# Performance work log

Measured on AMD Instinct MI355X. Metric: run time of the kernel, lower is better.

The kernel has to match this reference:

```python
"""Hybrid bidirectional encoder trunk (DEPTH layers) applied to two request groups with the same weights.

Inputs:
  x_prompt   (BATCH, SEQ, D_MODEL)          x_sample   (DEC_BATCH, DEC_SEQ, D_MODEL)
  mem_prompt (BATCH, N_MEM, D_MODEL)        mem_sample (DEC_BATCH, N_MEM, D_MODEL)
  plus the shared parameter arrays.
Outputs: (y_prompt (BATCH, SEQ, D_MODEL), y_sample (DEC_BATCH, DEC_SEQ, D_MODEL)).

Even layers: [short gated conv | sliding-window GQA with sink | memory cross-attn] head groups.
Odd layers:  [axial-rotary GQA | differential attention | memory cross-attn] head groups.
Each layer: pre-RMSNorm -> one combined input projection (branch inputs + SiLU gate path)
-> branches -> concat -> * silu(gate) -> one output projection -> residual add.
"""
import math
import jax, jax.numpy as jnp
from jax import lax
import numpy as np

D_MODEL = 1024
BATCH = 8
SEQ = 8192
DEPTH = 4
DEC_BATCH = 8
DEC_SEQ = 4096

HEAD_DIM = 64
CONV_WIDTH = D_MODEL // 2
CONV_K = 3
SWA_HEADS = D_MODEL // 128
SWA_KV_HEADS = SWA_HEADS // 4
WINDOW = 128
AX_HEADS = D_MODEL // 128
AX_KV_HEADS = AX_HEADS // 4
DIFF_HEADS = D_MODEL // 256
MEM_HEADS = 4
N_MEM = 256
GRID_W = 64
Q_BLOCK = 128
ROPE_THETA = 10000.0
EPS = 1e-6
NEG = -1e30

SWA_Q = SWA_HEADS * HEAD_DIM
SWA_KV = SWA_KV_HEADS * HEAD_DIM
AX_Q = AX_HEADS * HEAD_DIM
AX_KV = AX_KV_HEADS * HEAD_DIM
DIFF_QK = 2 * DIFF_HEADS * HEAD_DIM
DIFF_V = DIFF_HEADS * 2 * HEAD_DIM
MEM_WIDTH = MEM_HEADS * HEAD_DIM
MIX_WIDTH = CONV_WIDTH + SWA_Q + MEM_WIDTH
EVEN_SPLITS = (CONV_WIDTH, CONV_WIDTH, CONV_WIDTH, SWA_Q, SWA_KV, SWA_KV, MEM_WIDTH, MIX_WIDTH)
ODD_SPLITS = (AX_Q, AX_KV, AX_KV, DIFF_QK, DIFF_QK, DIFF_V, MEM_WIDTH, MIX_WIDTH)
IN_WIDTH = sum(EVEN_SPLITS)
N_EVEN = (DEPTH + 1) // 2
N_ODD = DEPTH // 2


def rms_norm(x, g):
    xf = x.astype(jnp.float32)
    y = xf * lax.rsqrt(jnp.mean(xf * xf, axis=-1, keepdims=True) + EPS)
    return (y * g.astype(jnp.float32)).astype(x.dtype)


def heads(t, n):
    return t.reshape(t.shape[:-1] + (n, t.shape[-1] // n))


def split_cols(u, sizes):
    idx = [int(i) for i in np.cumsum(sizes)[:-1]]
    return jnp.split(u, idx, axis=-1)


def rope_angles(pos, dim):
    inv = ROPE_THETA ** (-jnp.arange(0, dim, 2, dtype=jnp.float32) / dim)
    return pos.astype(jnp.float32)[:, None] * inv[None, :]


def apply_rope(x, ang):
    cos = jnp.cos(ang)[None, :, None, :].astype(x.dtype)
    sin = jnp.sin(ang)[None, :, None, :].astype(x.dtype)
    x1, x2 = jnp.split(x, 2, axis=-1)
    return jnp.concatenate([x1 * cos - x2 * sin, x2 * cos + x1 * sin], axis=-1)


def axial_rope(x, row_ang, col_ang):
    half = HEAD_DIM // 2
    return jnp.concatenate([apply_rope(x[..., :half], row_ang),
                            apply_rope(x[..., half:], col_ang)], axis=-1)


def sweep_query_blocks(fn, q):
    b, s = q.shape[:2]
    nb = s // Q_BLOCK
    qb = jnp.moveaxis(q.reshape((b, nb, Q_BLOCK) + q.shape[2:]), 1, 0)
    out = jnp.moveaxis(lax.map(fn, qb), 0, 1)
    return out.reshape((b, s) + out.shape[3:])


def short_conv(gb, gc, hc, w):
    inner = gc * hc
    p = jnp.pad(inner, ((0, 0), (1, 1), (0, 0)))
    conv = p[:, :-2] * w[0] + p[:, 1:-1] * w[1] + p[:, 2:] * w[2]
    return gb * conv


def window_attention(q, k, v, sink):
    b, s, h, d = q.shape
    hkv = k.shape[2]
    g = h // hkv
    nb = s // WINDOW
    qb = q.reshape(b, nb, WINDOW, hkv, g, d)

    def band(t):
        tp = jnp.pad(t.reshape(b, nb, WINDOW, hkv, d), ((0, 0), (1, 1), (0, 0), (0, 0), (0, 0)))
        return jnp.concatenate([tp[:, :-2], tp[:, 1:-1], tp[:, 2:]], axis=2)

    kb, vb = band(k), band(v)
    sc = jnp.einsum('bnqkgd,bnjkd->bnkgqj', qb, kb, preferred_element_type=jnp.float32) * (d ** -0.5)
    blk = jnp.arange(nb)[:, None, None]
    qpos = blk * WINDOW + jnp.arange(WINDOW)[None, :, None]
    kpos = (blk - 1) * WINDOW + jnp.arange(3 * WINDOW)[None, None, :]
    mask = (jnp.abs(qpos - kpos) <= WINDOW) & (kpos >= 0) & (kpos < s)
    sc = jnp.where(mask[None, :, None, None], sc, NEG)
    sink_l = jnp.broadcast_to(sink.astype(jnp.float32).reshape(1, 1, hkv, g, 1, 1), sc.shape[:-1] + (1,))
    p = jax.nn.softmax(jnp.concatenate([sc, sink_l], axis=-1), axis=-1)[..., :-1]
    o = jnp.einsum('bnkgqj,bnjkd->bnqkgd', p.astype(v.dtype), vb)
    return o.reshape(b, s, h * d)


def dense_gqa(q, k, v):
    b, s, h, d = q.shape
    hkv = k.shape[2]
    g = h // hkv
    scale = d ** -0.5

    def block(qi):
        sc = jnp.einsum('bqkgd,bskd->bkgqs', qi, k, preferred_element_type=jnp.float32) * scale
        p = jax.nn.softmax(sc, axis=-1).astype(v.dtype)
        return jnp.einsum('bkgqs,bskd->bqkgd', p, v)

    o = sweep_query_blocks(block, q.reshape(b, s, hkv, g, d))
    return o.reshape(b, s, h * d)


def diff_attention(q, k, v, lam_vec, subln_g, layer):
    b, s, h2, d = q.shape
    h = h2 // 2
    lambda_init = 0.8 - 0.6 * math.exp(-0.3 * layer)
    lv = lam_vec.astype(jnp.float32)
    lam = jnp.exp(jnp.sum(lv[0] * lv[1])) - jnp.exp(jnp.sum(lv[2] * lv[3])) + lambda_init
    scale = d ** -0.5

    def block(qi):
        sc = jnp.einsum('bqhd,bshd->bhqs', qi, k, preferred_element_type=jnp.float32) * scale
        p = jax.nn.softmax(sc, axis=-1).reshape(b, h, 2, qi.shape[1], s)
        a = p[:, :, 0] - lam * p[:, :, 1]
        return jnp.einsum('bhqs,bshe->bqhe', a.astype(v.dtype), v)

    o = sweep_query_blocks(block, q)
    o = rms_norm(o, subln_g) * (1.0 - lambda_init)
    return o.reshape(b, s, h * 2 * d)


def memory_attention(q, mk, mv):
    b, s, hm, d = q.shape
    sc = jnp.einsum('bqhd,bmhd->bhqm', q, mk, preferred_element_type=jnp.float32) * (d ** -0.5)
    p = jax.nn.softmax(sc, axis=-1).astype(mv.dtype)
    return jnp.einsum('bhqm,bmhd->bqhd', p, mv).reshape(b, s, hm * d)


def trunk(x, mem, norm_g, w_in, w_out, mem_norm_g, w_mem_kv, mem_qk_g, conv_w, swa_qk_g,
          swa_sink, ax_qk_g, diff_qk_g, diff_lambda, diff_subln_g):
    b, s, _ = x.shape
    rows = s // GRID_W
    ang_1d = rope_angles(jnp.arange(s), HEAD_DIM)
    row_ang = rope_angles(jnp.repeat(jnp.arange(rows), GRID_W), HEAD_DIM // 2)
    col_ang = rope_angles(jnp.tile(jnp.arange(GRID_W), rows), HEAD_DIM // 2)
    for l in range(DEPTH):
        h = rms_norm(x, norm_g[l])
        u = h @ w_in[l]
        mkv = rms_norm(mem, mem_norm_g[l]) @ w_mem_kv[l]
        mk, mv = jnp.split(mkv, 2, axis=-1)
        mk = rms_norm(heads(mk, MEM_HEADS), mem_qk_g[l, 1])
        mv = heads(mv, MEM_HEADS)
        if l % 2 == 0:
            e = l // 2
            gb, gc, hc, q, k, v, mq, z = split_cols(u, EVEN_SPLITS)
            y1 = short_conv(gb, gc, hc, conv_w[e])
            q = apply_rope(rms_norm(heads(q, SWA_HEADS), swa_qk_g[e, 0]), ang_1d)
            k = apply_rope(rms_norm(heads(k, SWA_KV_HEADS), swa_qk_g[e, 1]), ang_1d)
            y2 = window_attention(q, k, heads(v, SWA_KV_HEADS), swa_sink[e])
        else:
            o = l // 2
            q, k, v, dq, dk, dv, mq, z = split_cols(u, ODD_SPLITS)
            q = axial_rope(rms_norm(heads(q, AX_HEADS), ax_qk_g[o, 0]), row_ang, col_ang)
            k = axial_rope(rms_norm(heads(k, AX_KV_HEADS), ax_qk_g[o, 1]), row_ang, col_ang)
            y1 = dense_gqa(q, k, heads(v, AX_KV_HEADS))
            dq = apply_rope(rms_norm(heads(dq, 2 * DIFF_HEADS), diff_qk_g[o, 0]), ang_1d)
            dk = apply_rope(rms_norm(heads(dk, 2 * DIFF_HEADS), diff_qk_g[o, 1]), ang_1d)
            y2 = diff_attention(dq, dk, heads(dv, DIFF_HEADS), diff_lambda[o], diff_subln_g[o], l)
        mq = rms_norm(heads(mq, MEM_HEADS), mem_qk_g[l, 0])
        ym = memory_attention(mq, mk, mv)
        y = jnp.concatenate([y1, y2, ym], axis=-1)
        x = x + (y * jax.nn.silu(z)) @ w_out[l]
    return x


def setup_inputs(seed: int = 0) -> dict:
    key = jax.random.key(seed)
    ks = jax.random.split(key, 18)
    f32 = jnp.float32
    nrm = lambda k, shp, sc: jax.random.normal(k, shp, f32) * sc
    gain = lambda k, shp: 1.0 + 0.02 * jax.random.normal(k, shp, f32)
    return {
        'x_prompt': nrm(ks[0], (BATCH, SEQ, D_MODEL), 1.0),
        'x_sample': nrm(ks[1], (DEC_BATCH, DEC_SEQ, D_MODEL), 1.0),
        'mem_prompt': nrm(ks[2], (BATCH, N_MEM, D_MODEL), 1.0),
        'mem_sample': nrm(ks[3], (DEC_BATCH, N_MEM, D_MODEL), 1.0),
        'norm_g': gain(ks[4], (DEPTH, D_MODEL)),
        'w_in': nrm(ks[5], (DEPTH, D_MODEL, IN_WIDTH), D_MODEL ** -0.5),
        'w_out': nrm(ks[6], (DEPTH, MIX_WIDTH, D_MODEL), MIX_WIDTH ** -0.5),
        'mem_norm_g': gain(ks[7], (DEPTH, D_MODEL)),
        'w_mem_kv': nrm(ks[8], (DEPTH, D_MODEL, 2 * MEM_WIDTH), D_MODEL ** -0.5),
        'mem_qk_g': gain(ks[9], (DEPTH, 2, HEAD_DIM)),
        'conv_w': nrm(ks[10], (N_EVEN, CONV_K, CONV_WIDTH), CONV_K ** -0.5),
        'swa_qk_g': gain(ks[11], (N_EVEN, 2, HEAD_DIM)),
        'swa_sink': nrm(ks[12], (N_EVEN, SWA_HEADS), 0.5),
        'ax_qk_g': gain(ks[13], (N_ODD, 2, HEAD_DIM)),
        'diff_qk_g': gain(ks[14], (N_ODD, 2, HEAD_DIM)),
        'diff_lambda': nrm(ks[15], (N_ODD, 4, HEAD_DIM), 0.1),
        'diff_subln_g': gain(ks[16], (N_ODD, 2 * HEAD_DIM)),
    }


def reference(x_prompt, x_sample, mem_prompt, mem_sample, norm_g, w_in, w_out, mem_norm_g,
              w_mem_kv, mem_qk_g, conv_w, swa_qk_g, swa_sink, ax_qk_g, diff_qk_g,
              diff_lambda, diff_subln_g):
    y_prompt = trunk(x_prompt, mem_prompt, norm_g, w_in, w_out, mem_norm_g, w_mem_kv, mem_qk_g,
                     conv_w, swa_qk_g, swa_sink, ax_qk_g, diff_qk_g, diff_lambda, diff_subln_g)
    y_sample = trunk(x_sample, mem_sample, norm_g, w_in, w_out, mem_norm_g, w_mem_kv, mem_qk_g,
                     conv_w, swa_qk_g, swa_sink, ax_qk_g, diff_qk_g, diff_lambda, diff_subln_g)
    return (y_prompt, y_sample)
```

## Files before the change

kernel.hip:

```cpp
#include <hip/hip_runtime.h>
#include <hip/hip_cooperative_groups.h>
#include <cstdint>
#include <cstdio>
namespace cg = cooperative_groups;

#ifndef MULTI_LAUNCH
#define MULTI_LAUNCH 0
#endif

#ifndef PROBE_ODD
#define PROBE_ODD 0
#endif
#ifndef PROBE_EVEN
#define PROBE_EVEN 0
#endif
#ifndef PROBE_GIN
#define PROBE_GIN 0
#endif
#define DI __device__ __forceinline__
#define LAS __attribute__((address_space(3)))
typedef unsigned short bf16_t;
typedef short bf16x8 __attribute__((ext_vector_type(8)));
typedef short s16x4 __attribute__((ext_vector_type(4)));
typedef float f32x16 __attribute__((ext_vector_type(16)));
typedef float f32x4 __attribute__((ext_vector_type(4)));
typedef unsigned u32x4 __attribute__((ext_vector_type(4)));
typedef unsigned u32x2 __attribute__((ext_vector_type(2)));

constexpr int NTOK = 98304, NTOKP = 65536, UW = 3840, DM = 1024, MIXW = 1280;
constexpr int NTHREADS = 512;
constexpr int AT = 256;
constexpr int LDS_BYTES = 131072;
constexpr float EPSF = 1e-6f;
constexpr float LOG2E = 1.4426950408889634f;
constexpr int NPHASE = 16;

struct Params {
  const float *xp, *xs, *memp, *mems, *norm_g, *w_in, *w_out, *mem_norm_g, *w_mem_kv, *mem_qk_g, *conv_w, *swa_qk_g,
      *swa_sink, *ax_qk_g, *diff_qk_g, *diff_lambda, *diff_subln_g;
  float* out;
  bf16_t *u, *xb, *wt_in, *wt_out, *wt_mem, *memb, *memkv;
  float *rstd, *rstd_mem, *tab1c, *tab1s, *tabac, *tabas, *lam;
  int phase_lo, phase_hi, probe, pad_;
};

typedef __bf16 bf16x2_t __attribute__((ext_vector_type(2)));
typedef float f32x2 __attribute__((ext_vector_type(2)));
DI unsigned cvtpk(float lo, float hi) { f32x2 v = {lo, hi}; bf16x2_t b = __builtin_convertvector(v, bf16x2_t); return __builtin_bit_cast(unsigned, b); }
DI float bf2f(unsigned short b) { return __uint_as_float(((unsigned)b) << 16); }
DI float bflo(unsigned w) { return __uint_as_float(w << 16); }
DI float bfhi(unsigned w) { return __uint_as_float(w & 0xffff0000u); }
DI int ltid() { int t; asm volatile("v_mov_b32 %0, %1" : "=v"(t) : "v"(threadIdx.x)); return t; }
DI int crow(int i, int h) { return (i & 3) + 8 * (i >> 2) + 4 * h; }
DI float swapmax(float v) { auto rr = __builtin_amdgcn_permlane32_swap(__float_as_uint(v), __float_as_uint(v), false, false); return fmaxf(__uint_as_float(rr[0]), __uint_as_float(rr[1])); }
DI float swapsum(float v) { auto rr = __builtin_amdgcn_permlane32_swap(__float_as_uint(v), __float_as_uint(v), false, false); return __uint_as_float(rr[0]) + __uint_as_float(rr[1]); }
// ... 6 lines not shown
  else { int tt = t - NTOKP; S = 4096; seq0 = NTOKP + (tt & ~4095); pos = tt & 4095; sq = 8 + (tt >> 12); }
}

DI void transpose_tile(char* lds, const float* src, const float* g, bf16_t* dst, int K, int N, int k0, int n0) {
  float* tile = (float*)lds;
  const int tid = ltid(), a = tid >> 6, b = tid & 63;
#pragma unroll 4
  for (int i = 0; i < 8; ++i) { int kk = i * 8 + a; float v = src[(size_t)(k0 + kk) * N + n0 + b]; if (g) v *= g[k0 + kk]; tile[kk * 65 + b] = v; }
  __syncthreads();
#pragma unroll 4
  for (int i = 0; i < 8; ++i) { int nn = i * 8 + a; float v = tile[b * 65 + nn]; dst[(size_t)(n0 + nn) * K + k0 + b] = (bf16_t)(cvtpk(v, v) & 0xffffu); }
  __syncthreads();
}

DI void norm_rows(const float* src, bf16_t* dst, float* rstd, int row_begin, int row_end, int gw, int nw) {
  const int lane = ltid() & 63;
  for (int row = row_begin + gw; row < row_end; row += nw) {
    const float* s = src + (size_t)(row - row_begin) * DM; bf16_t* d = dst + (size_t)row * DM;
    f32x4 v[4]; float ss = 0.f;
#pragma unroll
    for (int j = 0; j < 4; ++j) { v[j] = *(const f32x4*)(s + (lane + 64 * j) * 4); ss += v[j][0] * v[j][0] + v[j][1] * v[j][1] + v[j][2] * v[j][2] + v[j][3] * v[j][3]; }
#pragma unroll
    for (int o = 32; o > 0; o >>= 1) ss += shx(ss, lane, o);
#pragma unroll
    for (int j = 0; j < 4; ++j) { u32x2 w; w.x = cvtpk(v[j][0], v[j][1]); w.y = cvtpk(v[j][2], v[j][3]); *(u32x2*)(d + (lane + 64 * j) * 4) = w; }
    if (lane == 0) rstd[row] = rsqrtf(ss * (1.f / DM) + EPSF);
  }
}

DI void phase_prep(char* lds, const Params& p) {
  const int T_IN = 4 * 16 * 60, T_OUT = 4 * 20 * 16, T_MEM = 4 * 16 * 8;
  for (int t = blockIdx.x; t < T_IN + T_OUT + T_MEM; t += gridDim.x) {
    if (t < T_IN) { int l = t / 960, r = t % 960, kt = r / 60, nt = r % 60;
      transpose_tile(lds, p.w_in + (size_t)l * DM * UW, p.norm_g + l * DM, p.wt_in + (size_t)l * UW * DM, DM, UW, kt * 64, nt * 64); }
    else if (t < T_IN + T_OUT) { int tt = t - T_IN; int l = tt / 320, r = tt % 320, kt = r / 16, nt = r % 16;
      transpose_tile(lds, p.w_out + (size_t)l * MIXW * DM, nullptr, p.wt_out + (size_t)l * DM * MIXW, MIXW, DM, kt * 64, nt * 64); }
    else { int tt = t - T_IN - T_OUT; int l = tt / 128, r = tt % 128, kt = r / 8, nt = r % 8;
      transpose_tile(lds, p.w_mem_kv + (size_t)l * DM * 512, p.mem_norm_g + l * DM, p.wt_mem + (size_t)l * 512 * DM, DM, 512, kt * 64, nt * 64); }
  }
  const int gw = blockIdx.x * 8 + (ltid() >> 6), nw = gridDim.x * 8;
  norm_rows(p.memp, p.memb, p.rstd_mem, 0, 2048, gw, nw);
  norm_rows(p.mems, p.memb, p.rstd_mem, 2048, 4096, gw, nw);
  norm_rows(p.xp, p.xb, p.rstd, 0, NTOKP, gw, nw);
  norm_rows(p.xs, p.xb, p.rstd, NTOKP, NTOK, gw, nw);
  const int gt = blockIdx.x * NTHREADS + ltid(), nt_ = gridDim.x * NTHREADS;
  for (int i = gt; i < 8192 * 32; i += nt_) { int pos = i >> 5, f = i & 31; float inv = powf(10000.f, -(float)(2 * f) / 64.f); float ang = (float)pos * inv; p.tab1c[i] = cosf(ang); p.tab1s[i] = sinf(ang); }
  for (int i = gt; i < 128 * 16; i += nt_) { int pos = i >> 4, f = i & 15; float inv = powf(10000.f, -(float)(2 * f) / 32.f); float ang = (float)pos * inv; p.tabac[i] = cosf(ang); p.tabas[i] = sinf(ang); }
  if (blockIdx.x == 0 && ltid() < 64) {
    const int lane = ltid();
    for (int o = 0; o < 2; ++o) {
      const float* lv = p.diff_lambda + o * 256;
      float a = lv[lane] * lv[64 + lane], b = lv[128 + lane] * lv[192 + lane];
#pragma unroll
      for (int s = 32; s > 0; s >>= 1) { a += shx(a, lane, s); b += shx(b, lane, s); }
      float li = 0.8f - 0.6f * expf(-0.3f * (float)(2 * o + 1));
      if (lane == 0) { p.lam[o * 2] = expf(a) - expf(b) + li; p.lam[o * 2 + 1] = 1.f - li; }
      float g0 = fabsf(p.ax_qk_g[o * 128 + lane]), g1 = fabsf(p.ax_qk_g[o * 128 + 64 + lane]);
      float g2 = fabsf(p.diff_qk_g[o * 128 + lane]), g3 = fabsf(p.diff_qk_g[o * 128 + 64 + lane]);
#pragma unroll
      for (int s = 32; s > 0; s >>= 1) { g0 = fmaxf(g0, shx(g0, lane, s)); g1 = fmaxf(g1, shx(g1, lane, s)); g2 = fmaxf(g2, shx(g2, lane, s)); g3 = fmaxf(g3, shx(g3, lane, s)); }
      if (lane == 0) { p.lam[8 + o * 2] = 8.f * g0 * g1 * 1.02f * LOG2E; p.lam[8 + o * 2 + 1] = 8.f * g2 * g3 * 1.02f * LOG2E; }
    }
  }
}

struct GemmDesc { const bf16_t* A; const bf16_t* Bt; int lda, K, mtiles, ntiles, remap, seg2; };
enum { EPI_IN = 0, EPI_MEM = 1, EPI_OUT = 2 };

DI void head_store(f32x16 v0, f32x16 v1, float rs, int mode, const float* gain, const Params& p, int pos, bf16_t* orow, int h) {
  v0 *= rs; v1 *= rs;
  if (mode) {
    float ss = 0.f;
#pragma unroll
    for (int i = 0; i < 16; ++i) ss += v0[i] * v0[i] + v1[i] * v1[i];
    ss = swapsum(ss);
    const float inv = rsqrtf(ss * (1.f / 64.f) + EPSF);
#pragma unroll
    for (int g4 = 0; g4 < 4; ++g4) {
      const f32x4 ga = *(const f32x4*)(gain + 8 * g4 + 4 * h), gb = *(const f32x4*)(gain + 32 + 8 * g4 + 4 * h);
#pragma unroll
      for (int j = 0; j < 4; ++j) { v0[4 * g4 + j] *= inv * ga[j]; v1[4 * g4 + j] *= inv * gb[j]; }
    }
    if (mode == 2) {
#pragma unroll
      for (int g4 = 0; g4 < 4; ++g4) {
        const f32x4 c = *(const f32x4*)(p.tab1c + pos * 32 + 8 * g4 + 4 * h), s = *(const f32x4*)(p.tab1s + pos * 32 + 8 * g4 + 4 * h);
#pragma unroll
        for (int j = 0; j < 4; ++j) { const int i = 4 * g4 + j; const float x1 = v0[i], x2 = v1[i]; v0[i] = x1 * c[j] - x2 * s[j]; v1[i] = x2 * c[j] + x1 * s[j]; }
      }
    } else if (mode == 3) {
      const int row = pos >> 6, col = pos & 63;
#pragma unroll
      for (int g4 = 0; g4 < 2; ++g4) {
        const f32x4 c0 = *(const f32x4*)(p.tabac + row * 16 + 8 * g4 + 4 * h), s0 = *(const f32x4*)(p.tabas + row * 16 + 8 * g4 + 4 * h);
        const f32x4 c1 = *(const f32x4*)(p.tabac + col * 16 + 8 * g4 + 4 * h), s1 = *(const f32x4*)(p.tabas + col * 16 + 8 * g4 + 4 * h);
#pragma unroll
        for (int j = 0; j < 4; ++j) { const int i = 4 * g4 + j;
          float x1 = v0[i], x2 = v0[i + 8]; v0[i] = x1 * c0[j] - x2 * s0[j]; v0[i + 8] = x2 * c0[j] + x1 * s0[j];
          x1 = v1[i]; x2 = v1[i + 8]; v1[i] = x1 * c1[j] - x2 * s1[j]; v1[i + 8] = x2 * c1[j] + x1 * s1[j]; }
      }
    }
  }
#pragma unroll
  for (int g4 = 0; g4 < 4; ++g4) {
    u32x2 w0, w1; w0.x = cvtpk(v0[4 * g4], v0[4 * g4 + 1]); w0.y = cvtpk(v0[4 * g4 + 2], v0[4 * g4 + 3]);
    w1.x = cvtpk(v1[4 * g4], v1[4 * g4 + 1]); w1.y = cvtpk(v1[4 * g4 + 2], v1[4 * g4 + 3]);
    *(u32x2*)(orow + 8 * g4 + 4 * h) = w0; *(u32x2*)(orow + 32 + 8 * g4 + 4 * h) = w1;
  }
}

DI int in_mode(const Params& p, int layer, int n_h, const float*& gain) {
  int mode = 0; gain = p.mem_qk_g;
  if ((layer & 1) == 0) { const int e = layer >> 1;
    if (n_h >= 1536 && n_h < 2048) { mode = 2; gain = p.swa_qk_g + (e * 2) * 64; }
    else if (n_h >= 2048 && n_h < 2176) { mode = 2; gain = p.swa_qk_g + (e * 2 + 1) * 64; }
    else if (n_h >= 2304 && n_h < 2560) { mode = 1; gain = p.mem_qk_g + (layer * 2) * 64; }
  } else { const int o = layer >> 1;
    if (n_h < 512) { mode = 3; gain = p.ax_qk_g + (o * 2) * 64; }
    else if (n_h < 640) { mode = 3; gain = p.ax_qk_g + (o * 2 + 1) * 64; }
    else if (n_h >= 768 && n_h < 1280) { mode = 2; gain = p.diff_qk_g + (o * 2) * 64; }
    else if (n_h >= 1280 && n_h < 1792) { mode = 2; gain = p.diff_qk_g + (o * 2 + 1) * 64; }
    else if (n_h >= 2304 && n_h < 2560) { mode = 1; gain = p.mem_qk_g + (layer * 2) * 64; }
  }
  return mode;
}

template <int EPI>
DI void gemm_phase(char* lds, const Params& p, const GemmDesc g, int layer) {
  const int tid = ltid(), lane = tid & 63, wid = tid >> 6, wm = wid >> 1, wn = wid & 1, r = lane & 31, h = lane >> 5;
  const int srow = tid >> 3, sch = tid & 7;
// ... 36 lines not shown
        for (int i = 0; i < 16; ++i) acc[a][b][i] = 0.f;
    for (int kt = 0; kt < nk; kt += 2) {
      const bool last = kt + 2 >= nk;
      G_LOAD(Ag, Bg, kt + 1, ra0, rb0);
      __builtin_amdgcn_sched_barrier(0);
      G_COMPUTE(0);
      G_WRITE(1, ra0, rb0);
      __syncthreads();
      if (!last) G_LOAD(Ag, Bg, kt + 2, ra0, rb0); else if (has_next) G_LOAD(Agn, Bgn, 0, ra0, rb0);
      __builtin_amdgcn_sched_barrier(0);
      G_COMPUTE(1);
      if (!last || has_next) G_WRITE(0, ra0, rb0);
      __syncthreads();
    }
    const int n_w = nt * 256 + wn * 128;
    if (EPI == EPI_IN) {
#pragma unroll
      for (int hu = 0; hu < 2; ++hu) {
        const int n_h = n_w + 64 * hu; const float* gain; const int mode = in_mode(p, layer, n_h, gain);
#pragma unroll
        for (int mi = 0; mi < 2; ++mi) {
          const int t = mt * 256 + wm * 64 + mi * 32 + r;
          int S, seq0, pos, sq; tok_info(t, S, seq0, pos, sq);
          head_store(acc[mi][2 * hu], acc[mi][2 * hu + 1], p.rstd[t], mode, gain, p, pos, p.u + (size_t)t * UW + n_h, h);
        }
      }
    } else if (EPI == EPI_MEM) {
#pragma unroll
      for (int hu = 0; hu < 2; ++hu) {
        const int n_h = n_w + 64 * hu, l = n_h >> 9, c = n_h & 511;
        const int mode = c < 256 ? 1 : 0; const float* gain = p.mem_qk_g + (l * 2 + 1) * 64;
#pragma unroll
        for (int mi = 0; mi < 2; ++mi) {
          const int row = mt * 256 + wm * 64 + mi * 32 + r;
          head_store(acc[mi][2 * hu], acc[mi][2 * hu + 1], p.rstd_mem[row], mode, gain, p, 0, p.memkv + (size_t)row * 2048 + n_h, h);
        }
      }
    } else {
#pragma unroll
      for (int mi = 0; mi < 2; ++mi) {
        const int t = mt * 256 + wm * 64 + mi * 32 + r;
        const float* xin = layer == 0 ? (t < NTOKP ? p.xp + (size_t)t * DM : p.xs + (size_t)(t - NTOKP) * DM) : p.out + (size_t)t * DM;
        float* xo = p.out + (size_t)t * DM;
#pragma unroll
        for (int ni = 0; ni < 4; ++ni)
#pragma unroll
          for (int g4 = 0; g4 < 4; ++g4) {
            const int n = n_w + ni * 32 + 8 * g4 + 4 * h;
            f32x4 xv = *(const f32x4*)(xin + n);
#pragma unroll
            for (int j = 0; j < 4; ++j) xv[j] += acc[mi][ni][4 * g4 + j];
            *(f32x4*)(xo + n) = xv;
          }
      }
    }
    if (!has_next) break;
    q = qn; mt = mtn; nt = ntn; Ag = Agn; Bg = Bgn;
  }
#undef G_TILE
#undef G_LOAD
#undef G_WRITE
#undef G_COMPUTE
}

enum { AM_PLAIN = 0, AM_SWA = 1, AM_DIFF = 2 };
struct AttnJob {
  const bf16_t* q;
  const bf16_t* k[2];
  const bf16_t* v;
  int ldk, ldv;
  int tile_lo, tile_hi;
  float m_init, l_init;
  int qpos0;
  bf16_t* o;
  const bf16_t* z;
  float lam, oscale;
  const float* subg;
  int dry;
};

template <int DV, int NK, int MODE, bool FIXM, int GRP>
DI void attn_job(char* lds_wg, const AttnJob& J) {
  constexpr int NDV = DV / 32;
  constexpr float C = 0.125f * LOG2E;
  const int tid_wg = ltid(), tid = tid_wg & (AT - 1), lane = tid & 63, wid = tid >> 6, r = lane & 31, h = lane >> 5;
  char* lds = lds_wg + GRP * 65536;
  const int kstream = (NK == 2) ? (wid & 1) : 0;
  bf16x8 qf[4];
  const bf16_t* qrow = J.q + (size_t)r * UW + 8 * h;
#pragma unroll
  for (int ds = 0; ds < 4; ++ds) qf[ds] = *(const bf16x8*)(qrow + 16 * ds);
  f32x16 O[NDV];
#pragma unroll
  for (int d = 0; d < NDV; ++d)
#pragma unroll
    for (int i = 0; i < 16; ++i) O[d][i] = 0.f;
  float m = J.m_init, l = (h == 0) ? J.l_init : 0.f;
  f32x16 Osum;
#pragma unroll
  for (int i = 0; i < 16; ++i) Osum[i] = 0.f;
  const bf16x8 ones = {0x3F80, 0x3F80, 0x3F80, 0x3F80, 0x3F80, 0x3F80, 0x3F80, 0x3F80};
  const int ksrow = tid >> 3, ksch = tid & 7;
// ... 99 lines not shown
      if (it + 2 < nt) A_LOAD(J.tile_lo + it + 2, rk0, rv0);
      compute(0, J.tile_lo + it);
      A_WRITE(1, rk1, rv1);
      __syncthreads();
      if (it + 3 < nt) A_LOAD(J.tile_lo + it + 3, rk1, rv1);
      compute(1, J.tile_lo + it + 1);
      if (it + 2 < nt) A_WRITE(0, rk0, rv0);
      __syncthreads();
    } else {
      compute(0, J.tile_lo + it);
      __builtin_amdgcn_sched_barrier(0);
      A_LOAD(J.tile_lo + it + 1, rk0, rv0); A_WRITE(1, rk0, rv0);
      __syncthreads();
      compute(1, J.tile_lo + it + 1);
      __builtin_amdgcn_sched_barrier(0);
      if (it + 2 < nt) { A_LOAD(J.tile_lo + it + 2, rk0, rv0); A_WRITE(0, rk0, rv0); }
      __syncthreads();
    }
  }
#undef A_LOAD
#undef A_WRITE
  if (J.dry) return;
  const float lt = FIXM ? Osum[0] : swapsum(l);
  const float inv = 1.f / lt;
  if (MODE != AM_DIFF) {
    bf16_t* orow = J.o + (size_t)r * UW; const bf16_t* zrow = J.z + (size_t)r * UW;
#pragma unroll
    for (int d = 0; d < NDV; ++d)
#pragma unroll
      for (int g4 = 0; g4 < 4; ++g4) {
        const int dv = 32 * d + 8 * g4 + 4 * h;
        const u32x2 zw = *(const u32x2*)(zrow + dv);
        const float y0 = O[d][4 * g4] * inv * silu(bflo(zw.x)), y1 = O[d][4 * g4 + 1] * inv * silu(bfhi(zw.x));
        const float y2 = O[d][4 * g4 + 2] * inv * silu(bflo(zw.y)), y3 = O[d][4 * g4 + 3] * inv * silu(bfhi(zw.y));
        u32x2 w; w.x = cvtpk(y0, y1); w.y = cvtpk(y2, y3);
        *(u32x2*)(orow + dv) = w;
      }
  } else {
    float* sc = (float*)(lds + 32768) + (wid >> 1) * (DV * 32);
    if (wid & 1) {
      const float f = inv * J.lam;
#pragma unroll
      for (int d = 0; d < NDV; ++d)
#pragma unroll
        for (int i = 0; i < 16; ++i) sc[(32 * d + crow(i, h)) * 32 + r] = O[d][i] * f;
    }
    __syncthreads();
    if (!(wid & 1)) {
      float ss = 0.f;
#pragma unroll
      for (int d = 0; d < NDV; ++d)
#pragma unroll
        for (int i = 0; i < 16; ++i) { const float a = O[d][i] * inv - sc[(32 * d + crow(i, h)) * 32 + r]; O[d][i] = a; ss += a * a; }
      ss = swapsum(ss);
      const float rn = rsqrtf(ss * (1.f / DV) + EPSF) * J.oscale;
      bf16_t* orow = J.o + (size_t)r * UW; const bf16_t* zrow = J.z + (size_t)r * UW;
#pragma unroll
      for (int d = 0; d < NDV; ++d)
#pragma unroll
        for (int g4 = 0; g4 < 4; ++g4) {
          const int dv = 32 * d + 8 * g4 + 4 * h;
          const u32x2 zw = *(const u32x2*)(zrow + dv);
          const f32x4 sg = *(const f32x4*)(J.subg + dv);
          const float y0 = O[d][4 * g4] * rn * sg[0] * silu(bflo(zw.x)), y1 = O[d][4 * g4 + 1] * rn * sg[1] * silu(bfhi(zw.x));
          const float y2 = O[d][4 * g4 + 2] * rn * sg[2] * silu(bflo(zw.y)), y3 = O[d][4 * g4 + 3] * rn * sg[3] * silu(bfhi(zw.y));
          u32x2 w; w.x = cvtpk(y0, y1); w.y = cvtpk(y2, y3);
          *(u32x2*)(orow + dv) = w;
        }
    }
  }
}

#define ATTN_CALL(DV, NK, MODE, FIXM) do { if (grp) attn_job<DV, NK, MODE, FIXM, 1>(lds, J); else attn_job<DV, NK, MODE, FIXM, 0>(lds, J); } while (0)
DI void mem_jobs(char* lds, const Params& p, int layer, int dry) {
  const int grp = __builtin_amdgcn_readfirstlane(ltid() >> 8);
  const int wid = (ltid() >> 6) & 3, vb = blockIdx.x * 2 + grp, vg = gridDim.x * 2;
  for (int job = vb; job < 768 * 4; job += vg) {
    const int qb = job >> 2, hm = job & 3, t0 = qb * 128;
    int S, seq0, pos, sq; tok_info(t0, S, seq0, pos, sq);
    AttnJob J;
    bf16_t* qo = p.u + (size_t)(t0 + 32 * wid) * UW + 2304 + hm * 64;
    J.q = qo; J.o = qo; J.z = p.u + (size_t)(t0 + 32 * wid) * UW + 2560 + 1024 + hm * 64;
    J.k[0] = J.k[1] = p.memkv + (size_t)(sq * 256) * 2048 + layer * 512 + hm * 64; J.v = J.k[0] + 256; J.ldk = J.ldv = 2048;
    J.tile_lo = 0; J.tile_hi = 4; J.m_init = -1e30f; J.l_init = 0.f; J.qpos0 = 0; J.lam = 0.f; J.oscale = 0.f; J.subg = nullptr; J.dry = dry;
    ATTN_CALL(64, 1, AM_PLAIN, false);
  }
}

DI void phase_mix_even(char* lds, const Params& p, int layer, int dry) {
  const int grp = __builtin_amdgcn_readfirstlane(ltid() >> 8);
  const int e = layer >> 1, wid = (ltid() >> 6) & 3, vb = blockIdx.x * 2 + grp, vg = gridDim.x * 2;
  for (int job = vb; job < 768 * 8; job += vg) {
    const int qb = job >> 3, hq = job & 7, kvh = hq >> 2, t0 = qb * 128;
    int S, seq0, pos, sq; tok_info(t0, S, seq0, pos, sq);
    AttnJob J;
// ... 42 lines not shown
}

DI void phase_mix_odd(char* lds, const Params& p, int layer, int dry) {
  const int grp = __builtin_amdgcn_readfirstlane(ltid() >> 8);
  const int o = layer >> 1, wid = (ltid() >> 6) & 3;
  const int nx = (gridDim.x & 7) == 0 ? 8 : 1, bx = blockIdx.x % nx, bi = (blockIdx.x / nx) * 2 + grp, nbx = (gridDim.x / nx) * 2;
  const float mb_dense = p.lam[8 + o * 2], mb_diff = p.lam[8 + o * 2 + 1];
  const bool fix_dense = mb_dense < 43.f, fix_diff = mb_diff < 43.f;
#pragma unroll 1
  for (int part = 0; part < 2; ++part) {
    const int gshift = part ? 7 : 8, nv = (16 / nx) << gshift;
#pragma unroll 1
    for (int v = bi; v < nv; v += nbx) {
      const int j = ((bx + nx * (v >> gshift)) << gshift) + (v & ((1 << gshift) - 1));
      int g, qb, kvh, seq0, S;
      if (!part) { g = j & 3; qb = (j >> 2) & 63; kvh = (j >> 8) & 1; seq0 = (j >> 9) * 8192; S = 8192; }
      else { g = j & 3; qb = (j >> 2) & 31; kvh = (j >> 7) & 1; seq0 = NTOKP + (j >> 8) * 4096; S = 4096; }
      const int hq = kvh * 4 + g, t0 = seq0 + qb * 128 + 32 * wid;
      AttnJob J;
      bf16_t* qo = p.u + (size_t)t0 * UW + hq * 64;
      J.q = qo; J.o = qo; J.z = p.u + (size_t)t0 * UW + 2560 + hq * 64;
      J.k[0] = J.k[1] = p.u + (size_t)seq0 * UW + 512 + kvh * 64; J.v = p.u + (size_t)seq0 * UW + 640 + kvh * 64; J.ldk = J.ldv = UW;
      J.tile_lo = 0; J.tile_hi = S >> 6; J.l_init = 0.f; J.qpos0 = 0; J.lam = 0.f; J.oscale = 0.f; J.subg = nullptr; J.dry = dry;
      if (fix_dense) { J.m_init = mb_dense; ATTN_CALL(64, 1, AM_PLAIN, true); }
      else { J.m_init = -1e30f; ATTN_CALL(64, 1, AM_PLAIN, false); }
    }
  }
  const float lam = p.lam[o * 2], osc = p.lam[o * 2 + 1];
#pragma unroll 1
  for (int part = 0; part < 2; ++part) {
    const int gshift = part ? 6 : 7, nv = (32 / nx) << gshift;
#pragma unroll 1
    for (int v = bi; v < nv; v += nbx) {
      const int j = ((bx + nx * (v >> gshift)) << gshift) + (v & ((1 << gshift) - 1));
      int qb, hh, seq0, S;
      if (!part) { qb = j & 127; hh = (j >> 7) & 3; seq0 = (j >> 9) * 8192; S = 8192; }
      else { qb = j & 63; hh = (j >> 6) & 3; seq0 = NTOKP + (j >> 8) * 4096; S = 4096; }
      const int mp = wid & 1, sub = wid >> 1, t0 = seq0 + qb * 64 + sub * 32;
      AttnJob J;
      J.q = p.u + (size_t)t0 * UW + 768 + (2 * hh + mp) * 64;
      J.o = p.u + (size_t)t0 * UW + 768 + hh * 128; J.z = p.u + (size_t)t0 * UW + 2560 + 512 + hh * 128;
      J.k[0] = p.u + (size_t)seq0 * UW + 1280 + (2 * hh) * 64; J.k[1] = J.k[0] + 64; J.v = p.u + (size_t)seq0 * UW + 1792 + hh * 128; J.ldk = J.ldv = UW;
      J.tile_lo = 0; J.tile_hi = S >> 6; J.l_init = 0.f; J.qpos0 = 0; J.lam = lam; J.oscale = osc; J.subg = p.diff_subln_g + o * 128; J.dry = dry;
      if (fix_diff) { J.m_init = mb_diff; ATTN_CALL(128, 2, AM_DIFF, true); }
      else { J.m_init = -1e30f; ATTN_CALL(128, 2, AM_DIFF, false); }
    }
  }
// ... 9 lines not shown
  __shared__ __attribute__((aligned(16))) char lds[LDS_BYTES];
  int ph = p.phase_lo;
  if (ph == 0) {
    phase_prep(lds, p);
    ph = 1;
#if !MULTI_LAUNCH
    if (ph < p.phase_hi) cg::this_grid().sync();
#endif
  }
  for (; ph < p.phase_hi; ++ph) {
    {
      const int l = (ph - 1) >> 2, s = (ph - 1) & 3;
      if (s == 0) {
        if (l == 0) { GemmDesc g{p.memb, p.wt_mem, DM, DM, 16, 8, 0, 0}; gemm_phase<EPI_MEM>(lds, p, g, 0); }
        GemmDesc g{p.xb, p.wt_in + (size_t)l * UW * DM, DM, DM, NTOK / 256, UW / 256, 0, 0};
        const int nrep = ((p.probe >> 2) & 1) + 1;
#pragma unroll 1
        for (int rep = 0; rep < nrep; ++rep) gemm_phase<EPI_IN>(lds, p, g, l);
      } else if (s == 1) {
        const int nrep = ((l & 1) ? (p.probe & 1) : ((p.probe >> 1) & 1)) + 1;
#pragma unroll 1
        for (int rep = 0; rep < nrep; ++rep) {
          const int dry = rep + 1 < nrep;
          if (l & 1) phase_mix_odd(lds, p, l, dry); else phase_mix_even(lds, p, l, dry);
        }
      } else if (s == 2) {
        GemmDesc g{p.u, p.wt_out + (size_t)l * DM * MIXW, UW, MIXW, NTOK / 256, DM / 256, 1, (l & 1) ? 768 : 1536};
        gemm_phase<EPI_OUT>(lds, p, g, l);
      } else phase_norm(p);
    }
#if !MULTI_LAUNCH
    if (ph + 1 < p.phase_hi) cg::this_grid().sync();
#endif
  }
}

extern "C" void kernel_launch(void* const* d_in, const int* in_sizes, int n_in, void* d_out, int out_size, void* d_ws, size_t ws_size,
                              hipStream_t stream) {
  static int grid_blocks = 0;
  if (!grid_blocks) {
    int dev = 0, cus = 0, per_cu = 0;
    hipGetDevice(&dev);
    hipDeviceGetAttribute(&cus, hipDeviceAttributeMultiprocessorCount, dev);
    hipOccupancyMaxActiveBlocksPerMultiprocessor(&per_cu, fwd_kernel, NTHREADS, 0);
    if (per_cu > 1) per_cu = 1;
    if (per_cu < 1) per_cu = 1;
    grid_blocks = cus * per_cu;
// ... 36 lines not shown
```

Measured before the change: 17.83 ms.

## Pipeline dense attention, stage GEMM epilogue stores via LDS, fold rstd into norm

Adds a software-pipelined attention path (attn_pipe) with double-buffered K/V register prefetch, used for the fixed-max dense attention case. Shared finalization code moves into a helper. The in/mem/out GEMM epilogues now stage accumulator tiles through an extra 32KB LDS region so global writes and residual reads are coalesced 16-byte rows. Row RMS scaling is applied while writing the normalized bf16 activations instead of in the epilogue. Work-group half 1 gets raised wave priority during the mix phase. The larger LDS footprint may reduce occupancy, and the extra staging adds LDS traffic.

New measurement: 17.20 ms. 1.04x faster.

```diff
diff --git a/kernel.hip b/kernel.hip
--- a/kernel.hip
+++ b/kernel.hip
@@ -30,7 +30,7 @@
 constexpr int NTOK = 98304, NTOKP = 65536, UW = 3840, DM = 1024, MIXW = 1280;
 constexpr int NTHREADS = 512;
 constexpr int AT = 256;
-constexpr int LDS_BYTES = 131072;
+constexpr int LDS_BYTES = 131072 + 32768;
 constexpr float EPSF = 1e-6f;
 constexpr float LOG2E = 1.4426950408889634f;
 constexpr int NPHASE = 16;
@@ -83,9 +83,9 @@
     for (int j = 0; j < 4; ++j) { v[j] = *(const f32x4*)(s + (lane + 64 * j) * 4); ss += v[j][0] * v[j][0] + v[j][1] * v[j][1] + v[j][2] * v[j][2] + v[j][3] * v[j][3]; }
 #pragma unroll
     for (int o = 32; o > 0; o >>= 1) ss += shx(ss, lane, o);
-#pragma unroll
-    for (int j = 0; j < 4; ++j) { u32x2 w; w.x = cvtpk(v[j][0], v[j][1]); w.y = cvtpk(v[j][2], v[j][3]); *(u32x2*)(d + (lane + 64 * j) * 4) = w; }
-    if (lane == 0) rstd[row] = rsqrtf(ss * (1.f / DM) + EPSF);
+    const float rs = rsqrtf(ss * (1.f / DM) + EPSF);
+#pragma unroll
+    for (int j = 0; j < 4; ++j) { u32x2 w; w.x = cvtpk(v[j][0] * rs, v[j][1] * rs); w.y = cvtpk(v[j][2] * rs, v[j][3] * rs); *(u32x2*)(d + (lane + 64 * j) * 4) = w; }
   }
 }
 
@@ -128,7 +128,9 @@
 struct GemmDesc { const bf16_t* A; const bf16_t* Bt; int lda, K, mtiles, ntiles, remap, seg2; };
 enum { EPI_IN = 0, EPI_MEM = 1, EPI_OUT = 2 };
 
-DI void head_store(f32x16 v0, f32x16 v1, float rs, int mode, const float* gain, const Params& p, int pos, bf16_t* orow, int h) {
+DI void head_store(f32x16 v0, f32x16 v1, float rs, int mode, const float* gain, const Params& p, int pos, bf16_t* obase, int ldo, char* stg_wg) {
+  const int tid_ = ltid(), lane = tid_ & 63, r = lane & 31, h = lane >> 5;
+  char* stg = stg_wg + (tid_ >> 6) * 4096;
   v0 *= rs; v1 *= rs;
   if (mode) {
     float ss = 0.f;
@@ -166,7 +168,14 @@
   for (int g4 = 0; g4 < 4; ++g4) {
     u32x2 w0, w1; w0.x = cvtpk(v0[4 * g4], v0[4 * g4 + 1]); w0.y = cvtpk(v0[4 * g4 + 2], v0[4 * g4 + 3]);
     w1.x = cvtpk(v1[4 * g4], v1[4 * g4 + 1]); w1.y = cvtpk(v1[4 * g4 + 2], v1[4 * g4 + 3]);
-    *(u32x2*)(orow + 8 * g4 + 4 * h) = w0; *(u32x2*)(orow + 32 + 8 * g4 + 4 * h) = w1;
+    *(u32x2*)(stg + r * 128 + ((g4 ^ (r & 7)) << 4) + h * 8) = w0;
+    *(u32x2*)(stg + r * 128 + (((4 + g4) ^ (r & 7)) << 4) + h * 8) = w1;
+  }
+#pragma unroll
+  for (int j = 0; j < 4; ++j) {
+    const int row = (lane >> 3) + 8 * j, ch = lane & 7;
+    const u32x4 w = *(const u32x4*)(stg + row * 128 + ((ch ^ (row & 7)) << 4));
+    *(u32x4*)(obase + (size_t)row * ldo + ch * 8) = w;
   }
 }
 
@@ -249,7 +258,7 @@
         for (int mi = 0; mi < 2; ++mi) {
           const int t = mt * 256 + wm * 64 + mi * 32 + r;
           int S, seq0, pos, sq; tok_info(t, S, seq0, pos, sq);
-          head_store(acc[mi][2 * hu], acc[mi][2 * hu + 1], p.rstd[t], mode, gain, p, pos, p.u + (size_t)t * UW + n_h, h);
+          head_store(acc[mi][2 * hu], acc[mi][2 * hu + 1], 1.f, mode, gain, p, pos, p.u + (size_t)(t - r) * UW + n_h, UW, lds + 131072);
         }
       }
     } else if (EPI == EPI_MEM) {
@@ -260,25 +269,34 @@
 #pragma unroll
         for (int mi = 0; mi < 2; ++mi) {
           const int row = mt * 256 + wm * 64 + mi * 32 + r;
-          head_store(acc[mi][2 * hu], acc[mi][2 * hu + 1], p.rstd_mem[row], mode, gain, p, 0, p.memkv + (size_t)row * 2048 + n_h, h);
+          head_store(acc[mi][2 * hu], acc[mi][2 * hu + 1], 1.f, mode, gain, p, 0, p.memkv + (size_t)(row - r) * 2048 + n_h, 2048, lds + 131072);
         }
       }
     } else {
+      const int tid_ = ltid(), lane = tid_ & 63, r = lane & 31, h = lane >> 5;
+      char* stg = lds + 131072 + (tid_ >> 6) * 4096;
 #pragma unroll
       for (int mi = 0; mi < 2; ++mi) {
-        const int t = mt * 256 + wm * 64 + mi * 32 + r;
-        const float* xin = layer == 0 ? (t < NTOKP ? p.xp + (size_t)t * DM : p.xs + (size_t)(t - NTOKP) * DM) : p.out + (size_t)t * DM;
-        float* xo = p.out + (size_t)t * DM;
-#pragma unroll
-        for (int ni = 0; ni < 4; ++ni)
+        const int t0 = mt * 256 + wm * 64 + mi * 32;
+        const float* xin0 = layer == 0 ? (t0 < NTOKP ? p.xp + (size_t)t0 * DM : p.xs + (size_t)(t0 - NTOKP) * DM) : p.out + (size_t)t0 * DM;
+        float* xo0 = p.out + (size_t)t0 * DM;
+#pragma unroll
+        for (int ni = 0; ni < 4; ++ni) {
 #pragma unroll
           for (int g4 = 0; g4 < 4; ++g4) {
-            const int n = n_w + ni * 32 + 8 * g4 + 4 * h;
-            f32x4 xv = *(const f32x4*)(xin + n);
-#pragma unroll
-            for (int j = 0; j < 4; ++j) xv[j] += acc[mi][ni][4 * g4 + j];
-            *(f32x4*)(xo + n) = xv;
+            f32x4 v; v[0] = acc[mi][ni][4 * g4]; v[1] = acc[mi][ni][4 * g4 + 1]; v[2] = acc[mi][ni][4 * g4 + 2]; v[3] = acc[mi][ni][4 * g4 + 3];
+            *(f32x4*)(stg + r * 128 + (((2 * g4 + h) ^ (r & 7)) << 4)) = v;
           }
+#pragma unroll
+          for (int j = 0; j < 4; ++j) {
+            const int row = (lane >> 3) + 8 * j, ch = lane & 7;
+            const f32x4 a = *(const f32x4*)(stg + row * 128 + ((ch ^ (row & 7)) << 4));
+            const size_t off = (size_t)row * DM + n_w + ni * 32 + ch * 4;
+            f32x4 xv = *(const f32x4*)(xin0 + off);
+            xv += a;
+            *(f32x4*)(xo0 + off) = xv;
+          }
+        }
       }
     }
     if (!has_next) break;
@@ -305,6 +323,58 @@
   const float* subg;
   int dry;
 };
+
+template <int DV, int MODE>
+DI void attn_finalize(char* lds, const AttnJob& J, f32x16 (&O)[DV / 32], const float lt, const int wid, const int r, const int h) {
+  constexpr int NDV = DV / 32;
+  const float inv = 1.f / lt;
+  if (MODE != AM_DIFF) {
+    bf16_t* orow = J.o + (size_t)r * UW; const bf16_t* zrow = J.z + (size_t)r * UW;
+#pragma unroll
+    for (int d = 0; d < NDV; ++d)
+#pragma unroll
+      for (int g4 = 0; g4 < 4; ++g4) {
+        const int dv = 32 * d + 8 * g4 + 4 * h;
+        const u32x2 zw = *(const u32x2*)(zrow + dv);
+        const float y0 = O[d][4 * g4] * inv * silu(bflo(zw.x)), y1 = O[d][4 * g4 + 1] * inv * silu(bfhi(zw.x));
+        const float y2 = O[d][4 * g4 + 2] * inv * silu(bflo(zw.y)), y3 = O[d][4 * g4 + 3] * inv * silu(bfhi(zw.y));
+        u32x2 w; w.x = cvtpk(y0, y1); w.y = cvtpk(y2, y3);
+        *(u32x2*)(orow + dv) = w;
+      }
+  } else {
+    float* sc = (float*)(lds + 32768) + (wid >> 1) * (DV * 32);
+    if (wid & 1) {
+      const float f = inv * J.lam;
+#pragma unroll
+      for (int d = 0; d < NDV; ++d)
+#pragma unroll
+        for (int i = 0; i < 16; ++i) sc[(32 * d + crow(i, h)) * 32 + r] = O[d][i] * f;
+    }
+    __syncthreads();
+    if (!(wid & 1)) {
+      float ss = 0.f;
+#pragma unroll
+      for (int d = 0; d < NDV; ++d)
+#pragma unroll
+        for (int i = 0; i < 16; ++i) { const float a = O[d][i] * inv - sc[(32 * d + crow(i, h)) * 32 + r]; O[d][i] = a; ss += a * a; }
+      ss = swapsum(ss);
+      const float rn = rsqrtf(ss * (1.f / DV) + EPSF) * J.oscale;
+      bf16_t* orow = J.o + (size_t)r * UW; const bf16_t* zrow = J.z + (size_t)r * UW;
+#pragma unroll
+      for (int d = 0; d < NDV; ++d)
+#pragma unroll
+        for (int g4 = 0; g4 < 4; ++g4) {
+          const int dv = 32 * d + 8 * g4 + 4 * h;
+          const u32x2 zw = *(const u32x2*)(zrow + dv);
+          const f32x4 sg = *(const f32x4*)(J.subg + dv);
+          const float y0 = O[d][4 * g4] * rn * sg[0] * silu(bflo(zw.x)), y1 = O[d][4 * g4 + 1] * rn * sg[1] * silu(bfhi(zw.x));
+          const float y2 = O[d][4 * g4 + 2] * rn * sg[2] * silu(bflo(zw.y)), y3 = O[d][4 * g4 + 3] * rn * sg[3] * silu(bfhi(zw.y));
+          u32x2 w; w.x = cvtpk(y0, y1); w.y = cvtpk(y2, y3);
+          *(u32x2*)(orow + dv) = w;
+        }
+    }
+  }
+}
 
 template <int DV, int NK, int MODE, bool FIXM, int GRP>
 DI void attn_job(char* lds_wg, const AttnJob& J) {
@@ -450,55 +520,121 @@
 #undef A_WRITE
   if (J.dry) return;
   const float lt = FIXM ? Osum[0] : swapsum(l);
-  const float inv = 1.f / lt;
-  if (MODE != AM_DIFF) {
-    bf16_t* orow = J.o + (size_t)r * UW; const bf16_t* zrow = J.z + (size_t)r * UW;
-#pragma unroll
-    for (int d = 0; d < NDV; ++d)
-#pragma unroll
-      for (int g4 = 0; g4 < 4; ++g4) {
-        const int dv = 32 * d + 8 * g4 + 4 * h;
-        const u32x2 zw = *(const u32x2*)(zrow + dv);
-        const float y0 = O[d][4 * g4] * inv * silu(bflo(zw.x)), y1 = O[d][4 * g4 + 1] * inv * silu(bfhi(zw.x));
-        const float y2 = O[d][4 * g4 + 2] * inv * silu(bflo(zw.y)), y3 = O[d][4 * g4 + 3] * inv * silu(bfhi(zw.y));
-        u32x2 w; w.x = cvtpk(y0, y1); w.y = cvtpk(y2, y3);
-        *(u32x2*)(orow + dv) = w;
-      }
-  } else {
-    float* sc = (float*)(lds + 32768) + (wid >> 1) * (DV * 32);
-    if (wid & 1) {
-      const float f = inv * J.lam;
-#pragma unroll
-      for (int d = 0; d < NDV; ++d)
-#pragma unroll
-        for (int i = 0; i < 16; ++i) sc[(32 * d + crow(i, h)) * 32 + r] = O[d][i] * f;
-    }
+  attn_finalize<DV, MODE>(lds, J, O, lt, wid, r, h);
+}
+
+template <int DV, int NK, int MODE, int GRP>
+DI void attn_pipe(char* lds_wg, const AttnJob& J) {
+  constexpr int NDV = DV / 32;
+  constexpr float C = 0.125f * LOG2E;
+  constexpr int KST = NK * 8192, VST = DV * 128, VB = 2 * KST;
+  const int tid_wg = ltid(), tid = tid_wg & (AT - 1), lane = tid & 63, wid = tid >> 6, r = lane & 31, h = lane >> 5;
+  char* lds = lds_wg + GRP * 65536;
+  const int kstream = (NK == 2) ? (wid & 1) : 0;
+  bf16x8 qf[4];
+  const bf16_t* qrow = J.q + (size_t)r * UW + 8 * h;
+#pragma unroll
+  for (int ds = 0; ds < 4; ++ds) qf[ds] = *(const bf16x8*)(qrow + 16 * ds);
+  f32x16 O[NDV], Osum;
+#pragma unroll
+  for (int d = 0; d < NDV; ++d)
+#pragma unroll
+    for (int i = 0; i < 16; ++i) O[d][i] = 0.f;
+#pragma unroll
+  for (int i = 0; i < 16; ++i) Osum[i] = 0.f;
+  const bf16x8 ones = {0x3F80, 0x3F80, 0x3F80, 0x3F80, 0x3F80, 0x3F80, 0x3F80, 0x3F80};
+  const float nm = -J.m_init;
+  const int ksrow = tid >> 3, ksch = tid & 7;
+  const int kpi = (ksrow & ~12) | ((ksrow & 4) << 1) | ((ksrow & 8) >> 1);
+  const int ksoff = kpi * 128 + ((ksch ^ ((kpi >> 1) & 7)) << 4);
+  constexpr int VCH = DV / 8, VI = (64 * VCH) / AT;
+  const int vkey0 = tid / VCH, vc8 = (tid % VCH) * 8;
+  u32x4 rk0[NK][2], rv0[VI], rk1[NK][2], rv1[VI];
+#define K_LOAD(t, rk) do { const size_t kb_ = (size_t)(t) * 64; \
+    _Pragma("unroll") for (int s = 0; s < NK; ++s) _Pragma("unroll") for (int i = 0; i < 2; ++i) rk[s][i] = *(const u32x4*)(J.k[s] + (kb_ + ksrow + 32 * i) * J.ldk + ksch * 8); } while (0)
+#define V_LOAD(t, rv) do { const size_t kb_ = (size_t)(t) * 64; \
+    _Pragma("unroll") for (int i = 0; i < VI; ++i) rv[i] = *(const u32x4*)(J.v + (kb_ + vkey0 + (AT / VCH) * i) * J.ldv + vc8); } while (0)
+#define K_WRITE(st, rk) do { char* b_ = lds + (st) * KST; \
+    _Pragma("unroll") for (int s = 0; s < NK; ++s) _Pragma("unroll") for (int i = 0; i < 2; ++i) *(u32x4*)(b_ + s * 8192 + i * 4096 + ksoff) = rk[s][i]; } while (0)
+#define V_WRITE(st, rv) do { char* b_ = lds + VB + (st) * VST; \
+    _Pragma("unroll") for (int i = 0; i < VI; ++i) { const int key_ = vkey0 + (AT / VCH) * i; \
+      *(u32x4*)(b_ + ((key_ >> 3) * NDV + (vc8 >> 5)) * 512 + (key_ & 7) * 64 + (vc8 & 31) * 2) = rv[i]; } } while (0)
+  const int nt = J.tile_hi - J.tile_lo, t0 = J.tile_lo;
+  const int i16 = lane & 15;
+  const int vrd = h * NDV * 512 + (i16 >> 2) * 64 + (((lane >> 4) & 1) * 16 + (i16 & 3) * 4) * 2;
+  auto qk = [&](const int kst, f32x16& sA, f32x16& sB) __attribute__((always_inline)) {
+    const char* Kl = lds + kst * KST + kstream * 8192 + r * 128;
+#pragma unroll
+    for (int i = 0; i < 16; ++i) { sA[i] = 0.f; sB[i] = 0.f; }
+    bf16x8 ka[4], kb[4];
+#pragma unroll
+    for (int ds = 0; ds < 4; ++ds) { const int co = ((2 * ds + h) ^ ((r >> 1) & 7)) << 4; ka[ds] = *(const bf16x8*)(Kl + co); kb[ds] = *(const bf16x8*)(Kl + 4096 + co); }
+    __builtin_amdgcn_sched_barrier(0);
+#pragma unroll
+    for (int ds = 0; ds < 4; ++ds) { sA = MFMA32(ka[ds], qf[ds], sA); sB = MFMA32(kb[ds], qf[ds], sB); }
+  };
+  auto smpv = [&](const int vst, f32x16& sA, f32x16& sB) __attribute__((always_inline)) {
+    const char* Vl = lds + VB + vst * VST + vrd;
+    bf16x8 vf[4][NDV];
+#pragma unroll
+    for (int ks = 0; ks < 4; ++ks)
+#pragma unroll
+      for (int d = 0; d < NDV; ++d) {
+        const s16x4 lo = __builtin_amdgcn_ds_read_tr16_b64_v4i16((LAS s16x4*)(Vl + ks * 2 * NDV * 512 + d * 512));
+        const s16x4 hi = __builtin_amdgcn_ds_read_tr16_b64_v4i16((LAS s16x4*)(Vl + ks * 2 * NDV * 512 + d * 512 + 256));
+        vf[ks][d] = __builtin_shufflevector(lo, hi, 0, 1, 2, 3, 4, 5, 6, 7);
+      }
+    __builtin_amdgcn_sched_barrier(0);
+#pragma unroll
+    for (int i = 0; i < 16; ++i) { sA[i] = __builtin_amdgcn_exp2f(fmaf(sA[i], C, nm)); sB[i] = __builtin_amdgcn_exp2f(fmaf(sB[i], C, nm)); }
+    bf16x8 pf[4];
+    { u32x4 w;
+      w.x = cvtpk(sA[0], sA[1]); w.y = cvtpk(sA[2], sA[3]); w.z = cvtpk(sA[4], sA[5]); w.w = cvtpk(sA[6], sA[7]); pf[0] = __builtin_bit_cast(bf16x8, w);
+      w.x = cvtpk(sA[8], sA[9]); w.y = cvtpk(sA[10], sA[11]); w.z = cvtpk(sA[12], sA[13]); w.w = cvtpk(sA[14], sA[15]); pf[1] = __builtin_bit_cast(bf16x8, w);
+      w.x = cvtpk(sB[0], sB[1]); w.y = cvtpk(sB[2], sB[3]); w.z = cvtpk(sB[4], sB[5]); w.w = cvtpk(sB[6], sB[7]); pf[2] = __builtin_bit_cast(bf16x8, w);
+      w.x = cvtpk(sB[8], sB[9]); w.y = cvtpk(sB[10], sB[11]); w.z = cvtpk(sB[12], sB[13]); w.w = cvtpk(sB[14], sB[15]); pf[3] = __builtin_bit_cast(bf16x8, w); }
+#pragma unroll
+    for (int ks = 0; ks < 4; ++ks) Osum = MFMA32(ones, pf[ks], Osum);
+#pragma unroll
+    for (int ks = 0; ks < 4; ++ks)
+#pragma unroll
+      for (int d = 0; d < NDV; ++d) O[d] = MFMA32(vf[ks][d], pf[ks], O[d]);
+  };
+  K_LOAD(t0, rk0); V_LOAD(t0, rv0); K_LOAD(t0 + 1, rk1);
+  K_WRITE(0, rk0); V_WRITE(0, rv0); K_WRITE(1, rk1);
+  if (2 < nt) K_LOAD(t0 + 2, rk0);
+  V_LOAD(t0 + 1, rv0);
+  __syncthreads();
+  f32x16 eA, eB, oA, oB;
+  qk(0, eA, eB);
+  __syncthreads();
+  for (int j = 0; j < nt; j += 2) {
+    if (j + 3 < nt) K_LOAD(t0 + j + 3, rk1);
+    if (j + 2 < nt) V_LOAD(t0 + j + 2, rv1);
+    qk(1, oA, oB);
+    __builtin_amdgcn_sched_barrier(0);
+    smpv(0, eA, eB);
+    if (j + 2 < nt) K_WRITE(0, rk0);
+    V_WRITE(1, rv0);
     __syncthreads();
-    if (!(wid & 1)) {
-      float ss = 0.f;
-#pragma unroll
-      for (int d = 0; d < NDV; ++d)
-#pragma unroll
-        for (int i = 0; i < 16; ++i) { const float a = O[d][i] * inv - sc[(32 * d + crow(i, h)) * 32 + r]; O[d][i] = a; ss += a * a; }
-      ss = swapsum(ss);
-      const float rn = rsqrtf(ss * (1.f / DV) + EPSF) * J.oscale;
-      bf16_t* orow = J.o + (size_t)r * UW; const bf16_t* zrow = J.z + (size_t)r * UW;
-#pragma unroll
-      for (int d = 0; d < NDV; ++d)
-#pragma unroll
-        for (int g4 = 0; g4 < 4; ++g4) {
-          const int dv = 32 * d + 8 * g4 + 4 * h;
-          const u32x2 zw = *(const u32x2*)(zrow + dv);
-          const f32x4 sg = *(const f32x4*)(J.subg + dv);
-          const float y0 = O[d][4 * g4] * rn * sg[0] * silu(bflo(zw.x)), y1 = O[d][4 * g4 + 1] * rn * sg[1] * silu(bfhi(zw.x));
-          const float y2 = O[d][4 * g4 + 2] * rn * sg[2] * silu(bflo(zw.y)), y3 = O[d][4 * g4 + 3] * rn * sg[3] * silu(bfhi(zw.y));
-          u32x2 w; w.x = cvtpk(y0, y1); w.y = cvtpk(y2, y3);
-          *(u32x2*)(orow + dv) = w;
-        }
-    }
-  }
-}
-
+    if (j + 4 < nt) K_LOAD(t0 + j + 4, rk0);
+    if (j + 3 < nt) V_LOAD(t0 + j + 3, rv0);
+    if (j + 2 < nt) qk(0, eA, eB);
+    __builtin_amdgcn_sched_barrier(0);
+    smpv(1, oA, oB);
+    if (j + 3 < nt) K_WRITE(1, rk1);
+    if (j + 2 < nt) V_WRITE(0, rv1);
+    __syncthreads();
+  }
+#undef K_LOAD
+#undef V_LOAD
+#undef K_WRITE
+#undef V_WRITE
+  if (J.dry) return;
+  attn_finalize<DV, MODE>(lds, J, O, Osum[0], wid, r, h);
+}
+
+#define PIPE_CALL(DV, NK, MODE) do { if (grp) attn_pipe<DV, NK, MODE, 1>(lds, J); else attn_pipe<DV, NK, MODE, 0>(lds, J); } while (0)
 #define ATTN_CALL(DV, NK, MODE, FIXM) do { if (grp) attn_job<DV, NK, MODE, FIXM, 1>(lds, J); else attn_job<DV, NK, MODE, FIXM, 0>(lds, J); } while (0)
 DI void mem_jobs(char* lds, const Params& p, int layer, int dry) {
   const int grp = __builtin_amdgcn_readfirstlane(ltid() >> 8);
@@ -587,7 +723,7 @@
       J.q = qo; J.o = qo; J.z = p.u + (size_t)t0 * UW + 2560 + hq * 64;
       J.k[0] = J.k[1] = p.u + (size_t)seq0 * UW + 512 + kvh * 64; J.v = p.u + (size_t)seq0 * UW + 640 + kvh * 64; J.ldk = J.ldv = UW;
       J.tile_lo = 0; J.tile_hi = S >> 6; J.l_init = 0.f; J.qpos0 = 0; J.lam = 0.f; J.oscale = 0.f; J.subg = nullptr; J.dry = dry;
-      if (fix_dense) { J.m_init = mb_dense; ATTN_CALL(64, 1, AM_PLAIN, true); }
+      if (fix_dense) { J.m_init = mb_dense; PIPE_CALL(64, 1, AM_PLAIN); }
       else { J.m_init = -1e30f; ATTN_CALL(64, 1, AM_PLAIN, false); }
     }
   }
@@ -643,7 +779,9 @@
 #pragma unroll 1
         for (int rep = 0; rep < nrep; ++rep) {
           const int dry = rep + 1 < nrep;
+          if (ltid() >> 8) __builtin_amdgcn_s_setprio(1);
           if (l & 1) phase_mix_odd(lds, p, l, dry); else phase_mix_even(lds, p, l, dry);
+          __builtin_amdgcn_s_setprio(0);
         }
       } else if (s == 2) {
         GemmDesc g{p.u, p.wt_out + (size_t)l * DM * MIXW, UW, MIXW, NTOK / 256, DM / 256, 1, (l & 1) ? 768 : 1536};
```
